# Performance work log

Measured on AMD Instinct MI355X. Metric: run time of the kernel, lower is better.

The kernel has to match this reference:

```python
"""Hybrid streaming encoder trunk: DEPTH layers, one inference step serving two request groups with shared weights.

Each layer (pre-RMSNorm, plain residual adds):
  1. parallel head-group mixer: one combined input projection D_MODEL -> [B_gate | C_gate | V | U];
     group A (short gated conv, 512 channels): yA = B_gate * causal_dwconv3(C_gate * V)
     group B (S5 diagonal SSM, 32 groups x 16 channels, one 64-dim complex state per group):
        h_t = Abar h_{t-1} + Bbar u_t (lax.associative_scan), y = Re(C h) + D u, y = gelu(y) * sigmoid(gelu(y) W_glu)
     per-group RMSNorm, concat [yA | yB], one output projection.
  2. memory cross-attention (4 heads, head dim 256) into 256 memory tokens (K/V from RMSNorm(mem)).
  3. squared-ReLU MLP (hidden 4*D_MODEL).
Final RMSNorm.

Inputs:
  x_prompt (BATCH, SEQ, D_MODEL), x_sample (DEC_BATCH, DEC_SEQ, D_MODEL), mem_prompt (BATCH, 256, D_MODEL)
  state_conv   (DEPTH, DEC_BATCH, 2, 512)           last 2 conv-input rows (C_gate*V)
  state_ssm_re (DEPTH, DEC_BATCH, 32, 64)           real part of S5 state
  state_ssm_im (DEPTH, DEC_BATCH, 32, 64)           imaginary part of S5 state
  cache_mem_k  (DEPTH, DEC_BATCH, 256, 4, 256)      memory keys
  cache_mem_v  (DEPTH, DEC_BATCH, 256, 4, 256)      memory values
  followed by the per-layer stacked weights.
Output tuple:
  (y_prompt (BATCH, SEQ, D_MODEL),
   y_sample (DEC_BATCH, DEC_SEQ, D_MODEL),
   new_conv_prompt   (DEPTH, BATCH, 2, 512),
   new_ssm_re_prompt (DEPTH, BATCH, 32, 64),
   new_ssm_im_prompt (DEPTH, BATCH, 32, 64),
   new_mem_k_prompt  (DEPTH, BATCH, 256, 4, 256),
   new_mem_v_prompt  (DEPTH, BATCH, 256, 4, 256),
   new_conv_sample   (DEPTH, DEC_BATCH, 2, 512),
   new_ssm_re_sample (DEPTH, DEC_BATCH, 32, 64),
   new_ssm_im_sample (DEPTH, DEC_BATCH, 32, 64))
"""
import math
import jax, jax.numpy as jnp
from jax import lax

D_MODEL = 1024
BATCH = 32
SEQ = 2048
DEPTH = 2
DEC_BATCH = 16
DEC_SEQ = 64

MIX_WIDTH = D_MODEL
CONV_CH = MIX_WIDTH // 2
SSM_WIDTH = MIX_WIDTH - CONV_CH
CONV_K = 3
SSM_GROUP = 16
SSM_GROUPS = SSM_WIDTH // SSM_GROUP
SSM_STATE = 64
IN_PROJ_WIDTH = 3 * CONV_CH + SSM_WIDTH
N_MEM = 256
MEM_HEADS = 4
MEM_HEAD_DIM = D_MODEL // MEM_HEADS
D_FF = 4 * D_MODEL
EPS = 1e-6
DT_MIN = 1e-3
DT_MAX = 1e-1
A_RE_MAX = -1e-4


def _rmsnorm(x, g):
    x32 = x.astype(jnp.float32)
    inv = lax.rsqrt(jnp.mean(x32 * x32, axis=-1, keepdims=True) + EPS)
    return (x32 * inv * g.astype(jnp.float32)).astype(x.dtype)


def _short_conv(b_gate, c_gate, v, conv_state, conv_w):
    xin = c_gate * v
    s = xin.shape[1]
    xp = jnp.concatenate([conv_state.astype(xin.dtype), xin], axis=1)
    out = conv_w[0] * xp[:, 0:s]
    for k in range(1, CONV_K):
        out = out + conv_w[k] * xp[:, k:k + s]
    return b_gate * out, xp[:, -(CONV_K - 1):]


def _lin_combine(e1, e2):
    a1, b1 = e1
    a2, b2 = e2
    return (a1 * a2, a2 * b1 + b2)


def _s5(u, h0_re, h0_im, a_re, a_im, log_dt, b_re, b_im, c_re, c_im, d_skip, w_glu):
    f32 = jnp.float32
    bsz, s, _ = u.shape
    u32 = u.astype(f32).reshape(bsz, s, SSM_GROUPS, SSM_GROUP)
    lam = lax.complex(jnp.minimum(a_re.astype(f32), A_RE_MAX), a_im.astype(f32))
    dt = jnp.exp(log_dt.astype(f32))[:, None]
    a_bar = jnp.exp(lam * dt)
    b_mat = lax.complex(b_re.astype(f32), b_im.astype(f32))
    b_bar = ((a_bar - 1.0) / lam)[:, :, None] * b_mat
    bu = jnp.einsum('bsgh,gph->bsgp', u32.astype(jnp.complex64), b_bar)
    h0 = lax.complex(h0_re.astype(f32), h0_im.astype(f32))
    bu = bu.at[:, 0].add(a_bar * h0)
    a_el = jnp.broadcast_to(a_bar, (1, s) + a_bar.shape)
    _, h = lax.associative_scan(_lin_combine, (a_el, bu), axis=1)
    c_mat = lax.complex(c_re.astype(f32), c_im.astype(f32))
    y = jnp.real(jnp.einsum('bsgp,ghp->bsgh', h, c_mat)) + d_skip.astype(f32).reshape(SSM_GROUPS, SSM_GROUP) * u32
    y = jax.nn.gelu(y.reshape(bsz, s, SSM_WIDTH))
    y = y * jax.nn.sigmoid(y @ w_glu.astype(f32))
    h_last = h[:, -1]
    return (y.astype(u.dtype), jnp.real(h_last).astype(h0_re.dtype), jnp.imag(h_last).astype(h0_re.dtype))


def _mem_kv(mem, g_mem, w_k, w_v):
    b, m, _ = mem.shape
    mn = _rmsnorm(mem, g_mem)
    k = (mn @ w_k).reshape(b, m, MEM_HEADS, MEM_HEAD_DIM)
    v = (mn @ w_v).reshape(b, m, MEM_HEADS, MEM_HEAD_DIM)
    return k, v


def _mem_attend(xn, mem_k, mem_v, w_q, w_o):
    b, s, _ = xn.shape
    q = (xn @ w_q).reshape(b, s, MEM_HEADS, MEM_HEAD_DIM)
    scores = jnp.einsum('bshd,bmhd->bhsm', q, mem_k).astype(jnp.float32) / math.sqrt(MEM_HEAD_DIM)
    probs = jax.nn.softmax(scores, axis=-1).astype(xn.dtype)
    o = jnp.einsum('bhsm,bmhd->bshd', probs, mem_v).reshape(b, s, D_MODEL)
    return o @ w_o


def _layer(x, mem_k, mem_v, conv_state, h_re, h_im,
           g_mix, w_in, conv_w, a_re, a_im, log_dt, b_re, b_im, c_re, c_im, d_skip, w_glu,
           g_grp_a, g_grp_b, w_out, g_xattn, w_q, w_o, g_mlp, w_up, w_down):
    xn = _rmsnorm(x, g_mix)
    proj = xn @ w_in
    b_gate, c_gate, v, u = jnp.split(proj, [CONV_CH, 2 * CONV_CH, 3 * CONV_CH], axis=-1)
    y_a, new_conv = _short_conv(b_gate, c_gate, v, conv_state, conv_w)
    y_b, new_re, new_im = _s5(u, h_re, h_im, a_re, a_im, log_dt, b_re, b_im, c_re, c_im, d_skip, w_glu)
    y = jnp.concatenate([_rmsnorm(y_a, g_grp_a), _rmsnorm(y_b, g_grp_b)], axis=-1)
    x = x + y @ w_out
    x = x + _mem_attend(_rmsnorm(x, g_xattn), mem_k, mem_v, w_q, w_o)
    hdn = jnp.square(jax.nn.relu(_rmsnorm(x, g_mlp) @ w_up))
    x = x + hdn @ w_down
    return x, new_conv, new_re, new_im


def setup_inputs(seed: int = 0) -> dict:
    key = jax.random.key(seed)
    ks = jax.random.split(key, 40)
    f32 = jnp.float32

    def nrm(k, shape, fan_in):
        return jax.random.normal(k, shape, f32) * fan_in ** -0.5

    def gain(k, shape):
        return 1.0 + 0.02 * jax.random.normal(k, shape, f32)

    L, G, P, H = DEPTH, SSM_GROUPS, SSM_STATE, SSM_GROUP
    a_im_base = jnp.pi * jnp.arange(P, dtype=f32)
    return {
        "x_prompt": jax.random.normal(ks[0], (BATCH, SEQ, D_MODEL), f32),
        "x_sample": jax.random.normal(ks[1], (DEC_BATCH, DEC_SEQ, D_MODEL), f32),
        "mem_prompt": jax.random.normal(ks[2], (BATCH, N_MEM, D_MODEL), f32),
        "state_conv": jax.random.normal(ks[3], (L, DEC_BATCH, CONV_K - 1, CONV_CH), f32),
        "state_ssm_re": 0.5 * jax.random.normal(ks[4], (L, DEC_BATCH, G, P), f32),
        "state_ssm_im": 0.5 * jax.random.normal(ks[5], (L, DEC_BATCH, G, P), f32),
        "cache_mem_k": jax.random.normal(ks[6], (L, DEC_BATCH, N_MEM, MEM_HEADS, MEM_HEAD_DIM), f32),
        "cache_mem_v": jax.random.normal(ks[7], (L, DEC_BATCH, N_MEM, MEM_HEADS, MEM_HEAD_DIM), f32),
        "g_mix": gain(ks[8], (L, D_MODEL)),
        "w_in": nrm(ks[9], (L, D_MODEL, IN_PROJ_WIDTH), D_MODEL),
        "conv_w": nrm(ks[10], (L, CONV_K, CONV_CH), CONV_K),
        "ssm_a_re": -0.5 + 0.01 * jax.random.normal(ks[11], (L, G, P), f32),
        "ssm_a_im": a_im_base + 0.01 * jax.random.normal(ks[12], (L, G, P), f32),
        "ssm_log_dt": jax.random.uniform(ks[13], (L, G), f32, math.log(DT_MIN), math.log(DT_MAX)),
        "ssm_b_re": nrm(ks[14], (L, G, P, H), 2 * H),
        "ssm_b_im": nrm(ks[15], (L, G, P, H), 2 * H),
        "ssm_c_re": nrm(ks[16], (L, G, H, P), 2 * P),
        "ssm_c_im": nrm(ks[17], (L, G, H, P), 2 * P),
        "ssm_d": jax.random.normal(ks[18], (L, SSM_WIDTH), f32),
        "w_glu": nrm(ks[19], (L, SSM_WIDTH, SSM_WIDTH), SSM_WIDTH),
        "g_grp_a": gain(ks[20], (L, CONV_CH)),
        "g_grp_b": gain(ks[21], (L, SSM_WIDTH)),
        "w_out": nrm(ks[22], (L, MIX_WIDTH, D_MODEL), MIX_WIDTH),
        "g_xattn": gain(ks[23], (L, D_MODEL)),
        "g_mem": gain(ks[24], (L, D_MODEL)),
        "w_q": nrm(ks[25], (L, D_MODEL, D_MODEL), D_MODEL),
        "w_k": nrm(ks[26], (L, D_MODEL, D_MODEL), D_MODEL),
        "w_v": nrm(ks[27], (L, D_MODEL, D_MODEL), D_MODEL),
        "w_o": nrm(ks[28], (L, D_MODEL, D_MODEL), D_MODEL),
        "g_mlp": gain(ks[29], (L, D_MODEL)),
        "w_up": nrm(ks[30], (L, D_MODEL, D_FF), D_MODEL),
        "w_down": nrm(ks[31], (L, D_FF, D_MODEL), D_FF),
        "g_final": gain(ks[32], (D_MODEL,)),
    }


def reference(x_prompt, x_sample, mem_prompt, state_conv, state_ssm_re, state_ssm_im,
              cache_mem_k, cache_mem_v,
              g_mix, w_in, conv_w, ssm_a_re, ssm_a_im, ssm_log_dt, ssm_b_re, ssm_b_im,
              ssm_c_re, ssm_c_im, ssm_d, w_glu, g_grp_a, g_grp_b, w_out,
              g_xattn, g_mem, w_q, w_k, w_v, w_o, g_mlp, w_up, w_down, g_final):
    bp = x_prompt.shape[0]
    xp = x_prompt
    xs = x_sample
    conv_p, re_p, im_p, mk_p, mv_p = [], [], [], [], []
    conv_s, re_s, im_s = [], [], []
    zero_conv = jnp.zeros((bp, CONV_K - 1, CONV_CH), x_prompt.dtype)
    zero_h = jnp.zeros((bp, SSM_GROUPS, SSM_STATE), x_prompt.dtype)
    for l in range(DEPTH):
        lw = (g_mix[l], w_in[l], conv_w[l], ssm_a_re[l], ssm_a_im[l], ssm_log_dt[l],
              ssm_b_re[l], ssm_b_im[l], ssm_c_re[l], ssm_c_im[l], ssm_d[l], w_glu[l],
              g_grp_a[l], g_grp_b[l], w_out[l], g_xattn[l], w_q[l], w_o[l],
              g_mlp[l], w_up[l], w_down[l])
        mk, mv = _mem_kv(mem_prompt, g_mem[l], w_k[l], w_v[l])
        xp, c_new, r_new, i_new = _layer(xp, mk, mv, zero_conv, zero_h, zero_h, *lw)
        conv_p.append(c_new)
        re_p.append(r_new)
        im_p.append(i_new)
        mk_p.append(mk)
        mv_p.append(mv)
        xs, c_new, r_new, i_new = _layer(xs, cache_mem_k[l], cache_mem_v[l], state_conv[l],
                                         state_ssm_re[l], state_ssm_im[l], *lw)
        conv_s.append(c_new)
        re_s.append(r_new)
        im_s.append(i_new)
    y_prompt = _rmsnorm(xp, g_final)
    y_sample = _rmsnorm(xs, g_final)
    return (y_prompt, y_sample,
            jnp.stack(conv_p), jnp.stack(re_p), jnp.stack(im_p), jnp.stack(mk_p), jnp.stack(mv_p),
            jnp.stack(conv_s), jnp.stack(re_s), jnp.stack(im_s))
```

## Files before the change

kernel.hip:

```cpp
#include <hip/hip_runtime.h>
#include <hip/hip_cooperative_groups.h>
#include <cstdio>
#include <cstdint>
namespace cg = cooperative_groups;
#define NO_SMALL 1
#ifndef REP_PREP
#define REP_PREP 1
#endif
#ifndef REP_SCAN
#define REP_SCAN 1
#endif
#ifndef REP_ATTN
#define REP_ATTN 1
#endif
#ifndef REP_UP
#define REP_UP 1
#endif

#define LAS __attribute__((address_space(3)))
#define GAS __attribute__((address_space(1)))
typedef unsigned short bf16_t;
typedef short bf16x8 __attribute__((ext_vector_type(8)));
typedef short bf16x4 __attribute__((ext_vector_type(4)));
typedef float f32x2 __attribute__((ext_vector_type(2)));
// ... 7 lines not shown
constexpr int NMEM = 256, TM = NB * NMEM, TMS = NDB * NMEM;
constexpr int DFF = 4096, CH = 512;
constexpr float EPS = 1e-6f;
constexpr size_t O_YP = 0, O_YS = O_YP + (size_t)TP * D, O_CONVP = O_YS + (size_t)TS * D, O_REP = O_CONVP + (size_t)DEPTH * NB * 2 * CH,
                 O_IMP = O_REP + (size_t)DEPTH * NB * 32 * 64, O_MKP = O_IMP + (size_t)DEPTH * NB * 32 * 64, O_MVP = O_MKP + (size_t)DEPTH * TM * D,
                 O_CONVS = O_MVP + (size_t)DEPTH * TM * D, O_RES = O_CONVS + (size_t)DEPTH * NDB * 2 * CH, O_IMS = O_RES + (size_t)DEPTH * NDB * 32 * 64,
                 O_END = O_IMS + (size_t)DEPTH * NDB * 32 * 64;
constexpr size_t MiB = 1u << 20;
constexpr size_t WS_SS = 0;
constexpr size_t WS_W = 4 * MiB, W_LAYER = 31 * MiB;
constexpr size_t W_IN = 0, W_GLU = 4 * MiB, W_OUT = 4 * MiB + MiB / 2, W_Q = 6 * MiB + MiB / 2, W_KV = 8 * MiB + MiB / 2, W_O = 12 * MiB + MiB / 2,
                 W_UP = 14 * MiB + MiB / 2, W_DOWN = 22 * MiB + MiB / 2;
constexpr size_t WS_XB = 66 * MiB;
constexpr size_t WS_MNB = 196 * MiB;
constexpr size_t WS_KB = 212 * MiB;
constexpr size_t WS_VT = 244 * MiB;
constexpr size_t WS_KC = 276 * MiB;
constexpr size_t WS_VTC = 292 * MiB;
constexpr size_t WS_BIG = 308 * MiB;
constexpr size_t SZ_T512 = (size_t)T * 512 * 2;
constexpr size_t WS_BG = WS_BIG, WS_XIN = WS_BG + SZ_T512, WS_U = WS_XIN + SZ_T512, WS_YG = WS_U + SZ_T512, WS_YCAT = WS_YG + SZ_T512;
constexpr size_t WS_Q = WS_BG, WS_O = WS_U, WS_HDN = WS_BIG;
constexpr size_t WS_SMALL = WS_BIG + (size_t)T * DFF * 2;
constexpr size_t WS_END = WS_SMALL + 4 * MiB;
constexpr int SM_ARE = 0, SM_AIM = 4096, SM_LOGDT = 8192, SM_BRE = 8256, SM_BIM = SM_BRE + 65536, SM_CRE = SM_BIM + 65536, SM_CIM = SM_CRE + 65536, SM_SD = SM_CIM + 65536,
              SM_CONVW = SM_SD + 1024, SM_SCONV = SM_CONVW + 3072, SM_SRE = SM_SCONV + 32768, SM_SIM = SM_SRE + 65536, SM_GFIN = SM_SIM + 65536, SM_END = SM_GFIN + 1024;
static_assert(WS_YCAT + 2 * SZ_T512 <= WS_END, "ws map");

constexpr int LDS_BYTES = 256 * 528 + 1024;

template <class Tp> __device__ __forceinline__ Tp* as_global(Tp* p) {
#if defined(__HIP_DEVICE_COMPILE__)
    __builtin_assume(!__builtin_amdgcn_is_shared((const __attribute__((address_space(0))) void*)p) && !__builtin_amdgcn_is_private((const __attribute__((address_space(0))) void*)p));
#endif
    return p;
}
__device__ __forceinline__ unsigned cvt_pk_bf16(float lo, float hi) { unsigned r; asm volatile("v_cvt_pk_bf16_f32 %0, %1, %2" : "=v"(r) : "v"(lo), "v"(hi)); return r; }
__device__ __forceinline__ float bf_lo(unsigned w) { return __uint_as_float(w << 16); }
__device__ __forceinline__ float bf_hi(unsigned w) { return __uint_as_float(w & 0xffff0000u); }
__device__ __forceinline__ float wave_sum(float v) {
#pragma unroll
    for (int o = 1; o < 64; o <<= 1) v += __shfl_xor(v, o);
    return v;
}
#define LDS_WAIT() asm volatile("s_waitcnt lgkmcnt(0)" ::: "memory")

namespace pg8 {
constexpr int BM = 256, BK = 64, HALF = 128, HTB = HALF * BK * 2, STAGE_BYTES = 8 * HTB, NXCD = 8, WGM = 8;
__host__ __device__ __forceinline__ int lds_byte(int r, int c) { const int st = (r >> 4) * 2 + (c >> 5), rr = r & 15, cc = c & 31, ob = rr * 64 + cc * 2; return st * 1024 + (ob ^ (((ob >> 9) & 1) << 5)); }
__host__ __device__ __forceinline__ void stage_rc(int b, int& R, int& C) { const int st = b / 1024, sb = b % 1024, swz = sb ^ (((sb >> 9) & 1) << 5); R = (st >> 1) * 16 + swz / 64; C = (st & 1) * 32 + (swz % 64) / 2; }
__host__ __device__ __forceinline__ int perm32(int rho) { const int n = rho >> 4, i = rho & 15; return 8 * (i >> 2) + 4 * n + (i & 3); }

struct Unit { int pm, pn; };
struct Gemm { const bf16_t* A; const bf16_t* Bt; int M, N, K; };

struct StaticOrder {
    int nM, nN, nwg, G, c;
    __device__ void init(int M, int N, int G_, int c_) { nM = M / BM; nN = N / BM; nwg = nM * nN; G = G_; c = c_; }
    __device__ bool next(int i, Unit& u) const {
        const long L = (long)i * G + c; if (L >= nwg) return false;
        int wgid = (int)L; { const int q = nwg / NXCD, r = nwg % NXCD, xcd = wgid % NXCD, off = wgid / NXCD; wgid = (xcd < r ? xcd * (q + 1) : r * (q + 1) + (xcd - r) * q) + off; }
        const int nig = WGM * nN, gid = wgid / nig, fm = gid * WGM, gsz = (nM - fm) < WGM ? (nM - fm) : WGM;
        u.pm = fm + ((wgid % nig) % gsz); u.pn = (wgid % nig) / gsz; return true;
    }
};

template <class Epi, bool SP2>
__device__ __forceinline__ void gemm_phase(LAS unsigned char* lds, const Gemm g, const StaticOrder& S, const Epi& E) {
    int tid = threadIdx.x; asm volatile("" : "+v"(tid));
    const int wid = __builtin_amdgcn_readfirstlane(tid >> 6), lane = tid & 63, wr = wid >> 2, wc = wid & 3, fr = lane & 15, fq = lane >> 4;
    const int K = g.K, nt = K / BK;
    unsigned voffA[2], voffB[2];
#pragma unroll
    for (int i = 0; i < 2; ++i) { int R, C; stage_rc(tid * 16 + i * 8192, R, C); const int Rb = Epi::PERM ? ((R & ~31) + perm32(R & 31)) : R;
        voffA[i] = (unsigned)(R * K + C) * 2u; voffB[i] = (unsigned)(Rb * K + C) * 2u; }
    const size_t kstep = (size_t)(BK * 2);
    const size_t hstep = (size_t)HALF * K * 2;
    const size_t tstep = 2 * hstep;
    const unsigned ldsw = (unsigned)wid * 1024u;
    const int aoff = lds_byte(wr * 64 + fr, fq * 8), boff = lds_byte(wc * 32 + fr, fq * 8);
#define PG8_SA(b, h) (((b) * 2 + (h)) * HTB)
#define PG8_SB(b, h) ((4 + (b) * 2 + (h)) * HTB)
#define PG8_STAGE(bufoff, gbase, voff) do { _Pragma("unroll") for (int _i = 0; _i < 2; ++_i) \
        __builtin_amdgcn_global_load_lds((const unsigned*)((const char*)(gbase) + (voff)[_i]), (LAS unsigned*)(lds + (bufoff) + ldsw + _i * 8192), 16, 0, 0); } while (0)
#define PG8_LDA(dst, b, h) do { _Pragma("unroll") for (int m = 0; m < 4; ++m) _Pragma("unroll") for (int k = 0; k < 2; ++k) dst[m][k] = *(const LAS bf16x8*)(lds + PG8_SA(b, h) + aoff + m * 2048 + k * 1024); } while (0)
#define PG8_LDB(dst, b, h) do { _Pragma("unroll") for (int n = 0; n < 2; ++n) _Pragma("unroll") for (int k = 0; k < 2; ++k) dst[n][k] = *(const LAS bf16x8*)(lds + PG8_SB(b, h) + boff + n * 2048 + k * 1024); } while (0)
#define PG8_MMA(ai, bj, At, Bt) do { __builtin_amdgcn_s_setprio(1); _Pragma("unroll") for (int m = 0; m < 4; ++m) _Pragma("unroll") for (int n = 0; n < 2; ++n) _Pragma("unroll") for (int k = 0; k < 2; ++k) \
        acc[ai][bj][m][n] = __builtin_amdgcn_mfma_f32_16x16x32_bf16(Bt[n][k], At[m][k], acc[ai][bj][m][n], 0, 0, 0); __builtin_amdgcn_s_setprio(0); } while (0)
#define PG8_WAIT_V(n) asm volatile("s_waitcnt vmcnt(" #n ")" ::: "memory")
#define PG8_WAIT_L(n) asm volatile("s_waitcnt lgkmcnt(" #n ")" ::: "memory")
#define PG8_BAR __builtin_amdgcn_s_barrier()
#define PG8_SCHED __builtin_amdgcn_sched_barrier(0)
    Unit cur, nxt; int ui = 0;
    if (!S.next(0, cur)) return;
    f32x4 acc[2][2][4][2];
#pragma unroll
    for (int a = 0; a < 2; ++a)
#pragma unroll
        for (int b = 0; b < 2; ++b)
#pragma unroll
            for (int m = 0; m < 4; ++m)
#pragma unroll
                for (int n = 0; n < 2; ++n) acc[a][b][m][n] = (f32x4){0.f, 0.f, 0.f, 0.f};
    bf16x8 At[4][2], B0[2][2], B1[2][2];
    const char* cA = (const char*)g.A + (size_t)cur.pm * tstep; const char* cB = (const char*)g.Bt + (size_t)cur.pn * tstep;
    if constexpr (SP2) {
        PG8_STAGE(PG8_SB(0, 0), cB, voffB); PG8_STAGE(PG8_SB(0, 1), cB + hstep, voffB); PG8_STAGE(PG8_SA(0, 0), cA, voffA); PG8_STAGE(PG8_SA(0, 1), cA + hstep, voffA);
        if (wr == 1) PG8_BAR;
        PG8_WAIT_V(2); PG8_BAR;
        PG8_STAGE(PG8_SB(1, 0), cB + kstep, voffB); PG8_STAGE(PG8_SA(1, 0), cA + kstep, voffA); PG8_STAGE(PG8_SB(1, 1), cB + hstep + kstep, voffB);
        PG8_WAIT_V(6); PG8_BAR;
    } else {
        PG8_STAGE(PG8_SB(0, 0), cB, voffB); PG8_STAGE(PG8_SA(0, 0), cA, voffA); PG8_STAGE(PG8_SB(0, 1), cB + hstep, voffB); PG8_STAGE(PG8_SA(0, 1), cA + hstep, voffA);
        if (wr == 1) PG8_BAR;
        PG8_WAIT_V(4); PG8_BAR;
        PG8_STAGE(PG8_SB(1, 0), cB + kstep, voffB); PG8_STAGE(PG8_SA(1, 0), cA + kstep, voffA); PG8_STAGE(PG8_SB(1, 1), cB + hstep + kstep, voffB);
        PG8_WAIT_V(6); PG8_BAR;
    }
    for (;;) {
        const bool has_next = S.next(ui + 1, nxt);
        const char* nA = has_next ? (const char*)g.A + (size_t)nxt.pm * tstep : cA; const char* nB = has_next ? (const char*)g.Bt + (size_t)nxt.pn * tstep : cB;
        for (int t = 0; t < nt; t += 2) {
            const bool last = (t == nt - 2);
            const char* a1 = cA + (size_t)(t + 1) * kstep;
            const char* a2 = last ? nA : cA + (size_t)(t + 2) * kstep; const char* b2 = last ? nB : cB + (size_t)(t + 2) * kstep;
            const char* a3 = a2 + kstep; const char* b3 = b2 + kstep;
            if constexpr (Epi::MID) { if (t == (nt >> 1)) E.mid(acc, cur, wr, fr); }
            if constexpr (SP2) {
            PG8_LDB(B0, 0, 0); PG8_LDB(B1, 0, 1); PG8_SCHED; PG8_LDA(At, 0, 0); PG8_STAGE(PG8_SA(1, 1), a1 + hstep, voffA);
            PG8_WAIT_V(8); PG8_WAIT_L(0); PG8_BAR; PG8_MMA(0, 0, At, B0); PG8_MMA(0, 1, At, B1); PG8_BAR; PG8_SCHED;
            PG8_LDA(At, 0, 1); PG8_STAGE(PG8_SB(0, 0), b2, voffB); PG8_STAGE(PG8_SB(0, 1), b2 + hstep, voffB); PG8_STAGE(PG8_SA(0, 0), a2, voffA);
            PG8_WAIT_V(8); PG8_WAIT_L(0); PG8_BAR; PG8_MMA(1, 0, At, B0); PG8_MMA(1, 1, At, B1); PG8_BAR; PG8_SCHED;
            PG8_LDB(B0, 1, 0); PG8_LDB(B1, 1, 1); PG8_SCHED; PG8_LDA(At, 1, 0); PG8_STAGE(PG8_SA(0, 1), a2 + hstep, voffA);
            PG8_WAIT_V(8); PG8_WAIT_L(0); PG8_BAR; PG8_MMA(0, 0, At, B0); PG8_MMA(0, 1, At, B1); PG8_BAR; PG8_SCHED;
            PG8_LDA(At, 1, 1); PG8_STAGE(PG8_SB(1, 0), b3, voffB); PG8_STAGE(PG8_SB(1, 1), b3 + hstep, voffB); PG8_STAGE(PG8_SA(1, 0), a3, voffA);
            PG8_WAIT_V(8); PG8_WAIT_L(0); PG8_BAR; PG8_MMA(1, 0, At, B0); PG8_MMA(1, 1, At, B1); PG8_BAR; PG8_SCHED;
            } else {
            PG8_LDB(B0, 0, 0); PG8_SCHED; PG8_LDA(At, 0, 0); PG8_STAGE(PG8_SA(1, 1), a1 + hstep, voffA);
            PG8_WAIT_L(8); PG8_BAR; PG8_WAIT_L(0); PG8_MMA(0, 0, At, B0); PG8_BAR; PG8_SCHED;
            PG8_LDB(B1, 0, 1); PG8_STAGE(PG8_SB(0, 0), b2, voffB);
            PG8_BAR; PG8_WAIT_L(0); PG8_MMA(0, 1, At, B1); PG8_BAR;
            PG8_LDA(At, 0, 1); PG8_STAGE(PG8_SA(0, 0), a2, voffA);
            PG8_BAR; PG8_WAIT_L(0); PG8_MMA(1, 0, At, B0); PG8_BAR; PG8_SCHED;
            PG8_STAGE(PG8_SB(0, 1), b2 + hstep, voffB);
            PG8_WAIT_V(6); PG8_BAR; PG8_MMA(1, 1, At, B1); PG8_BAR;
            PG8_LDB(B0, 1, 0); PG8_SCHED; PG8_LDA(At, 1, 0); PG8_STAGE(PG8_SA(0, 1), a2 + hstep, voffA);
            PG8_WAIT_L(8); PG8_BAR; PG8_WAIT_L(0); PG8_MMA(0, 0, At, B0); PG8_BAR; PG8_SCHED;
            PG8_LDB(B1, 1, 1); PG8_STAGE(PG8_SB(1, 0), b3, voffB);
            PG8_BAR; PG8_WAIT_L(0); PG8_MMA(0, 1, At, B1); PG8_BAR;
            PG8_LDA(At, 1, 1); PG8_STAGE(PG8_SA(1, 0), a3, voffA);
            PG8_BAR; PG8_WAIT_L(0); PG8_MMA(1, 0, At, B0); PG8_BAR; PG8_SCHED;
            PG8_STAGE(PG8_SB(1, 1), b3 + hstep, voffB);
            PG8_WAIT_V(6); PG8_BAR; PG8_MMA(1, 1, At, B1); PG8_BAR;
            }
        }
        if (wr == 0) PG8_BAR;
        E(acc, cur, wr, wc, fr, fq);
        if (!has_next) break;
#pragma unroll
        for (int a = 0; a < 2; ++a)
#pragma unroll
            for (int b = 0; b < 2; ++b)
#pragma unroll
                for (int m = 0; m < 4; ++m)
#pragma unroll
                    for (int n = 0; n < 2; ++n) acc[a][b][m][n] = (f32x4){0.f, 0.f, 0.f, 0.f};
        cur = nxt; cA = nA; cB = nB; ++ui;
        if (wr == 1) PG8_BAR;
    }
    PG8_WAIT_V(0);
    PG8_BAR;
#undef PG8_SA
#undef PG8_SB
#undef PG8_STAGE
#undef PG8_LDA
// ... 265 lines not shown
#pragma unroll
            for (int f = 0; f < 2; ++f) acc[m][f] = (f32x4){0.f, 0.f, 0.f, 0.f};
        const int ng = K >> 7;
        bf16x8 A0[4], A1[4], B0[4], B1[4], C0[4], C1[4], D0[4], D1[4];
#define SG_LOAD(a0, a1, b0, b1, g) do { _Pragma("unroll") for (int j = 0; j < 4; ++j) { const size_t ko = (size_t)((g) * 4 + j) * 64; \
            a0[j] = *(const GAS bf16x8*)(pa + ko); a1[j] = *(const GAS bf16x8*)(pa + a16 + ko); b0[j] = *(const GAS bf16x8*)(pb0 + ko); b1[j] = *(const GAS bf16x8*)(pb1 + ko); } } while (0)
#define SG_MMA(a0, a1, b0, b1) do { _Pragma("unroll") for (int j = 0; j < 4; ++j) { \
            acc[0][0] = __builtin_amdgcn_mfma_f32_16x16x32_bf16(b0[j], a0[j], acc[0][0], 0, 0, 0); acc[0][1] = __builtin_amdgcn_mfma_f32_16x16x32_bf16(b1[j], a0[j], acc[0][1], 0, 0, 0); \
            acc[1][0] = __builtin_amdgcn_mfma_f32_16x16x32_bf16(b0[j], a1[j], acc[1][0], 0, 0, 0); acc[1][1] = __builtin_amdgcn_mfma_f32_16x16x32_bf16(b1[j], a1[j], acc[1][1], 0, 0, 0); } } while (0)
        SG_LOAD(A0, A1, B0, B1, 0);
        for (int g = 0; g < ng; g += 2) {
            if constexpr (Epi::MID) { if (g == (ng >> 1)) E.mid_small(acc, r0, fr); }
            SG_LOAD(C0, C1, D0, D1, g + 1);
            SG_MMA(A0, A1, B0, B1);
            if (g + 2 < ng) SG_LOAD(A0, A1, B0, B1, g + 2);
            SG_MMA(C0, C1, D0, D1);
        }
#undef SG_LOAD
#undef SG_MMA
        E.small(acc, r0, cb, fr, fq);
    }
}

struct Args { const float* in[33]; float* out; unsigned char* ws; };
enum { I_XP = 0, I_XS, I_MEM, I_SCONV, I_SRE, I_SIM, I_CK, I_CV, I_GMIX, I_WIN, I_CONVW, I_ARE, I_AIM, I_LOGDT, I_BRE, I_BIM, I_CRE, I_CIM, I_SD, I_WGLU,
       I_GA, I_GB, I_WOUT, I_GX, I_GMEM, I_WQ, I_WK, I_WV, I_WO, I_GMLP, I_WUP, I_WDOWN, I_GFIN };

typedef const float* const __attribute__((address_space(4)))* KTab;
__device__ __forceinline__ KTab ktab() { unsigned long long p = (unsigned long long)__builtin_amdgcn_kernarg_segment_ptr(); asm volatile("" : "+s"(p)); return (KTab)p; }
__device__ __forceinline__ float* ss_arr(unsigned char* ws, int idx) { return (float*)(ws + WS_SS) + (size_t)idx * T; }
__device__ __forceinline__ float* invmem_arr(unsigned char* ws) { return (float*)(ws + WS_SS) + (size_t)9 * T; }

__device__ __forceinline__ int inproj_src_col(int vc) {
    if (vc < 512 || vc >= 1536) return vc;
    const int q = (vc - 512) >> 8, r = (vc - 512) & 255;
    return r < 128 ? 512 + q * 128 + r : 1024 + q * 128 + (r - 128);
}
__device__ __forceinline__ void transpose_item(const float* W, int ldw, int srck0, int srcn0, const float* gain, float gscale, bf16_t* WT, int ldt, int dn0, int dk0, LAS float* scr, int lane) {
#pragma unroll 8
    for (int i = 0; i < 32; ++i) { const int kk = 2 * i + (lane >> 5); float v = ((const GAS float*)W)[(size_t)(srck0 + kk) * ldw + srcn0 + (lane & 31)];
        const float gsc = gain ? ((const GAS float*)gain)[kk] * gscale : gscale; scr[kk * 33 + (lane & 31)] = v * gsc; }
    LDS_WAIT();
    const int c = lane & 7;
#pragma unroll
    for (int j = 0; j < 4; ++j) { const int n = (lane >> 3) + 8 * j; const LAS float* s = scr + (8 * c) * 33 + n;
        u32x4 o; o.x = cvt_pk_bf16(s[0 * 33], s[1 * 33]); o.y = cvt_pk_bf16(s[2 * 33], s[3 * 33]); o.z = cvt_pk_bf16(s[4 * 33], s[5 * 33]); o.w = cvt_pk_bf16(s[6 * 33], s[7 * 33]);
// ... 368 lines not shown
}

constexpr bool USE_SP2 = true;
__global__ void __launch_bounds__(512, 2) hybrid_fwd(Args a) {
    extern __shared__ __attribute__((aligned(16))) unsigned char lds_raw[];
    LAS unsigned char* lds = (LAS unsigned char*)lds_raw;
    cg::grid_group grid = cg::this_grid();
    const int tid = threadIdx.x, lane = tid & 63, wave = __builtin_amdgcn_readfirstlane(tid >> 6);
    const int G = gridDim.x, bid = blockIdx.x;
    unsigned char* ws = as_global(a.ws);
    const int NGW = G * 8;

#ifndef NO_PREP
    for (int rep = 0; rep < REP_PREP; ++rep) { prep_phase(ws, lds, bid * 8 + wave, NGW, wave, lane); __syncthreads(); }
#endif
    grid.sync();

#define FRESH() unsigned char* wsp = ws; int ll = l, bb = bid, gg = G; asm volatile("" : "+s"(wsp), "+s"(ll), "+s"(bb), "+s"(gg)); wsp = as_global(wsp); float* outp = as_global(a.out); (void)outp; unsigned char* wl = wsp + WS_W + (size_t)ll * W_LAYER; (void)wl
#define SSA(k) ss_arr(wsp, 1 + 4 * ll + (k))
#pragma unroll 1
    for (int l = 0; l < DEPTH; ++l) {
        {
            FRESH();
            pg8::Gemm g{(const bf16_t*)(wsp + WS_XB), (const bf16_t*)(wl + W_IN), T, 2048, D}; pg8::StaticOrder S; S.init(T, 2048, gg, bb);
            EpiInProj E{(bf16_t*)(wsp + WS_BG), (bf16_t*)(wsp + WS_XIN), (bf16_t*)(wsp + WS_U), ll == 0 ? ss_arr(wsp, 0) : ss_arr(wsp, 4), outp + O_CONVP + (size_t)ll * NB * 2 * CH, outp + O_CONVS + (size_t)ll * NDB * 2 * CH};
#ifndef NO_GEMM
            pg8::gemm_phase<EpiInProj, USE_SP2>(lds, g, S, E);
#endif
#ifndef NO_SMALL
            small_gemm(g.A, g.Bt, 2048, D, E, bb >= (gg >> 1) ? bb - (gg >> 1) : -1, gg >> 1);
#endif
        }
        {
            FRESH();
            pg8::Gemm g{(const bf16_t*)(wsp + WS_MNB), (const bf16_t*)(wl + W_KV), TM, 2048, D}; pg8::StaticOrder S; S.init(TM, 2048, gg, bb);
            EpiKV E{outp + O_MKP + (size_t)ll * TM * D, outp + O_MVP + (size_t)ll * TM * D, (bf16_t*)(wsp + WS_KB) + (size_t)ll * TM * D, invmem_arr(wsp)};
#ifndef NO_GEMM
            pg8::gemm_phase<EpiKV, USE_SP2>(lds, g, S, E);
#endif
        }
        {
            FRESH();
            pg8::Gemm g{(const bf16_t*)(wl + W_KV) + (size_t)D * D, (const bf16_t*)(wsp + WS_MNB), D, TM, D}; pg8::StaticOrder S; S.init(D, TM, gg, (bb + gg - (32 % gg)) % gg);
            EpiVT E{(bf16_t*)(wsp + WS_VT) + (size_t)ll * D * TM, invmem_arr(wsp)};
#ifndef NO_GEMM
            pg8::gemm_phase<EpiVT, USE_SP2>(lds, g, S, E);
#endif
        }
        grid.sync();
        {
            FRESH();
            int tid2 = threadIdx.x; asm volatile("" : "+v"(tid2)); const int lane2 = tid2 & 63;
            const int w = wave * gg + bb; const int NGW2 = gg * 8;
            for (int rep = 0; rep < REP_SCAN; ++rep) {
#ifndef NO_SCAN
            for (int it = w; it < NB * 32 + NDB * 32; it += NGW2) scan_item(wsp, outp, ll, it, lds + wave * SCAN_LDS_WAVE, lane2);
#endif
#ifndef NO_CONV
            for (int run = NGW2 - 1 - w; run < T / 64; run += NGW2) conv_run(wsp, ll, run, lane2);
#endif
            }
        }
        grid.sync();
        {
            FRESH();
            pg8::Gemm g{(const bf16_t*)(wsp + WS_YG), (const bf16_t*)(wl + W_GLU), T, CH, CH}; pg8::StaticOrder S; S.init(T, CH, gg, bb);
            EpiGLU E{(const bf16_t*)(wsp + WS_YG), (bf16_t*)(wsp + WS_YCAT), SSA(0)};
#ifndef NO_GEMM
            pg8::gemm_phase<EpiGLU, USE_SP2>(lds, g, S, E);
#endif
#ifndef NO_SMALL
            small_gemm(g.A, g.Bt, CH, CH, E, bb, gg);
#endif
        }
        grid.sync();
        {
            FRESH();
            pg8::Gemm g{(const bf16_t*)(wsp + WS_YCAT), (const bf16_t*)(wl + W_OUT), T, D, D}; pg8::StaticOrder S; S.init(T, D, gg, bb);
            EpiRes<true> E{(bf16_t*)(wsp + WS_XB), SSA(1), SSA(0)};
#ifndef NO_GEMM
            pg8::gemm_phase<EpiRes<true>, USE_SP2>(lds, g, S, E);
#endif
#ifndef NO_SMALL
            small_gemm(g.A, g.Bt, D, D, E, bb, gg);
#endif
        }
        grid.sync();
        {
            FRESH();
            pg8::Gemm g{(const bf16_t*)(wsp + WS_XB), (const bf16_t*)(wl + W_Q), T, D, D}; pg8::StaticOrder S; S.init(T, D, gg, bb);
            EpiScale<0> E{(bf16_t*)(wsp + WS_Q), D, SSA(1)};
#ifndef NO_GEMM
            pg8::gemm_phase<EpiScale<0>, USE_SP2>(lds, g, S, E);
#endif
#ifndef NO_SMALL
            small_gemm(g.A, g.Bt, D, D, E, bb, gg);
#endif
        }
        grid.sync();
        {
            FRESH();
#ifndef NO_ATTN
            for (int rep = 0; rep < REP_ATTN; ++rep) attn_phase(wsp, ll, lds, gg, bb);
#endif
        }
        grid.sync();
        {
            FRESH();
            pg8::Gemm g{(const bf16_t*)(wsp + WS_O), (const bf16_t*)(wl + W_O), T, D, D}; pg8::StaticOrder S; S.init(T, D, gg, bb);
            EpiRes<false> E{(bf16_t*)(wsp + WS_XB), SSA(2), nullptr};
#ifndef NO_GEMM
            pg8::gemm_phase<EpiRes<false>, USE_SP2>(lds, g, S, E);
#endif
#ifndef NO_SMALL
            small_gemm(g.A, g.Bt, D, D, E, bb, gg);
#endif
        }
        grid.sync();
        {
            FRESH();
            pg8::Gemm g{(const bf16_t*)(wsp + WS_XB), (const bf16_t*)(wl + W_UP), T, DFF, D}; pg8::StaticOrder S; S.init(T, DFF, gg, bb);
            EpiScale<1> E{(bf16_t*)(wsp + WS_HDN), DFF, SSA(2)};
#ifndef NO_GEMM
            for (int rep = 0; rep < REP_UP; ++rep) pg8::gemm_phase<EpiScale<1>, USE_SP2>(lds, g, S, E);
#endif
#ifndef NO_SMALL
            small_gemm(g.A, g.Bt, DFF, D, E, bb, gg);
#endif
        }
        grid.sync();
        {
            FRESH();
            pg8::Gemm g{(const bf16_t*)(wsp + WS_HDN), (const bf16_t*)(wl + W_DOWN), T, D, DFF}; pg8::StaticOrder S; S.init(T, D, gg, bb);
            EpiRes<false> E{(bf16_t*)(wsp + WS_XB), SSA(3), nullptr};
#ifndef NO_GEMM
            pg8::gemm_phase<EpiRes<false>, USE_SP2>(lds, g, S, E);
#endif
#ifndef NO_SMALL
            small_gemm(g.A, g.Bt, D, DFF, E, bb, gg);
#endif
        }
        grid.sync();
    }
    {
        int tid3 = threadIdx.x; asm volatile("" : "+v"(tid3)); const int lane = tid3 & 63;
        const bf16_t* XB = (const bf16_t*)(ws + WS_XB); const float* ssf = ss_arr(ws, 1 + 4 + 3); const GAS float* gf = (const GAS float*)(ws + WS_SMALL) + SM_GFIN;
        f32x4 gv[4];
#pragma unroll
        for (int j = 0; j < 4; ++j) gv[j] = *(const GAS f32x4*)(gf + 256 * j + 4 * lane);
        for (int m0 = (bid * 8 + wave) * 4; m0 < T; m0 += NGW * 4) {
            u32x2 wv[4][4]; float inv[4];
#pragma unroll
            for (int r = 0; r < 4; ++r) { const GAS u32x2* xr = (const GAS u32x2*)(XB + (size_t)(m0 + r) * D) + lane;
#pragma unroll
                for (int j = 0; j < 4; ++j) wv[r][j] = xr[64 * j];
                inv[r] = rsqrtf(((const GAS float*)ssf)[m0 + r] * (1.0f / D) + EPS); }
#pragma unroll
            for (int r = 0; r < 4; ++r) { GAS f32x4* o = (GAS f32x4*)(a.out + (size_t)(m0 + r) * D) + lane;
#pragma unroll
                for (int j = 0; j < 4; ++j) { const u32x2 w = wv[r][j]; o[64 * j] = (f32x4){bf_lo(w.x), bf_hi(w.x), bf_lo(w.y), bf_hi(w.y)} * inv[r] * gv[j]; } }
        }
    }
}
// ... 21 lines not shown
```

Before: 5.270 ms.

## Split-K the sample-group down projection with fp32 partial slabs and reduce pass

The MLP down projection is split: prompt rows keep the normal tiled GEMM, while the small sample-group rows run as a 4-way split-K GEMM. Each split writes fp32 partial tiles into a new scratch region, and after a grid sync a reduction pass sums them, adds the residual, writes bf16 and records row sum-of-squares for the next norm. The GEMM core gains separate A/B leading dimensions and a per-unit K offset so it can serve both layouts. The aim is more parallel work for the small tail that would otherwise leave most workgroups idle, at the cost of an extra grid sync, scratch traffic and a separate reduction phase.

```diff
diff --git a/kernel.hip b/kernel.hip
--- a/kernel.hip
+++ b/kernel.hip
@@ -53,7 +53,8 @@
 constexpr size_t WS_BG = WS_BIG, WS_XIN = WS_BG + SZ_T512, WS_U = WS_XIN + SZ_T512, WS_YG = WS_U + SZ_T512, WS_YCAT = WS_YG + SZ_T512;
 constexpr size_t WS_Q = WS_BG, WS_O = WS_U, WS_HDN = WS_BIG;
 constexpr size_t WS_SMALL = WS_BIG + (size_t)T * DFF * 2;
-constexpr size_t WS_END = WS_SMALL + 4 * MiB;
+constexpr size_t WS_SCR = WS_SMALL + 4 * MiB;
+constexpr size_t WS_END = WS_SCR + 16 * MiB;
 constexpr int SM_ARE = 0, SM_AIM = 4096, SM_LOGDT = 8192, SM_BRE = 8256, SM_BIM = SM_BRE + 65536, SM_CRE = SM_BIM + 65536, SM_CIM = SM_CRE + 65536, SM_SD = SM_CIM + 65536,
               SM_CONVW = SM_SD + 1024, SM_SCONV = SM_CONVW + 3072, SM_SRE = SM_SCONV + 32768, SM_SIM = SM_SRE + 65536, SM_GFIN = SM_SIM + 65536, SM_END = SM_GFIN + 1024;
 static_assert(WS_YCAT + 2 * SZ_T512 <= WS_END, "ws map");
@@ -82,8 +83,8 @@
 __host__ __device__ __forceinline__ void stage_rc(int b, int& R, int& C) { const int st = b / 1024, sb = b % 1024, swz = sb ^ (((sb >> 9) & 1) << 5); R = (st >> 1) * 16 + swz / 64; C = (st & 1) * 32 + (swz % 64) / 2; }
 __host__ __device__ __forceinline__ int perm32(int rho) { const int n = rho >> 4, i = rho & 15; return 8 * (i >> 2) + 4 * n + (i & 3); }
 
-struct Unit { int pm, pn; };
-struct Gemm { const bf16_t* A; const bf16_t* Bt; int M, N, K; };
+struct Unit { int pm, pn, ko; };
+struct Gemm { const bf16_t* A; const bf16_t* Bt; int M, N, K, lda, ldb; };
 
 struct StaticOrder {
     int nM, nN, nwg, G, c;
@@ -92,22 +93,30 @@
         const long L = (long)i * G + c; if (L >= nwg) return false;
         int wgid = (int)L; { const int q = nwg / NXCD, r = nwg % NXCD, xcd = wgid % NXCD, off = wgid / NXCD; wgid = (xcd < r ? xcd * (q + 1) : r * (q + 1) + (xcd - r) * q) + off; }
         const int nig = WGM * nN, gid = wgid / nig, fm = gid * WGM, gsz = (nM - fm) < WGM ? (nM - fm) : WGM;
-        u.pm = fm + ((wgid % nig) % gsz); u.pn = (wgid % nig) / gsz; return true;
+        u.pm = fm + ((wgid % nig) % gsz); u.pn = (wgid % nig) / gsz; u.ko = 0; return true;
     }
 };
-
-template <class Epi, bool SP2>
-__device__ __forceinline__ void gemm_phase(LAS unsigned char* lds, const Gemm g, const StaticOrder& S, const Epi& E) {
+struct KSplitOrder {
+    int nN, nS, nwg, G, c, kslice_bytes;
+    __device__ void init(int M, int N, int nS_, int kslice, int G_, int c_) { nN = N / BM; nS = nS_; nwg = (M / BM) * nN * nS; G = G_; c = c_; kslice_bytes = kslice * 2; }
+    __device__ bool next(int i, Unit& u) const {
+        const long L = (long)i * G + c; if (L >= nwg) return false;
+        const int l = (int)L, sidx = l % nS, t = l / nS; u.pn = t % nN; u.pm = t / nN; u.ko = sidx * kslice_bytes; return true;
+    }
+};
+
+template <class Epi, bool SP2, class Sched>
+__device__ __forceinline__ void gemm_phase(LAS unsigned char* lds, const Gemm g, const Sched& S, const Epi& E) {
     int tid = threadIdx.x; asm volatile("" : "+v"(tid));
     const int wid = __builtin_amdgcn_readfirstlane(tid >> 6), lane = tid & 63, wr = wid >> 2, wc = wid & 3, fr = lane & 15, fq = lane >> 4;
     const int K = g.K, nt = K / BK;
     unsigned voffA[2], voffB[2];
 #pragma unroll
     for (int i = 0; i < 2; ++i) { int R, C; stage_rc(tid * 16 + i * 8192, R, C); const int Rb = Epi::PERM ? ((R & ~31) + perm32(R & 31)) : R;
-        voffA[i] = (unsigned)(R * K + C) * 2u; voffB[i] = (unsigned)(Rb * K + C) * 2u; }
+        voffA[i] = (unsigned)(R * g.lda + C) * 2u; voffB[i] = (unsigned)(Rb * g.ldb + C) * 2u; }
     const size_t kstep = (size_t)(BK * 2);
-    const size_t hstep = (size_t)HALF * K * 2;
-    const size_t tstep = 2 * hstep;
+    const size_t hstep = (size_t)HALF * g.lda * 2, hstepB = (size_t)HALF * g.ldb * 2;
+    const size_t tstep = 2 * hstep, tstepB = 2 * hstepB;
     const unsigned ldsw = (unsigned)wid * 1024u;
     const int aoff = lds_byte(wr * 64 + fr, fq * 8), boff = lds_byte(wc * 32 + fr, fq * 8);
 #define PG8_SA(b, h) (((b) * 2 + (h)) * HTB)
@@ -134,23 +143,23 @@
 #pragma unroll
                 for (int n = 0; n < 2; ++n) acc[a][b][m][n] = (f32x4){0.f, 0.f, 0.f, 0.f};
     bf16x8 At[4][2], B0[2][2], B1[2][2];
-    const char* cA = (const char*)g.A + (size_t)cur.pm * tstep; const char* cB = (const char*)g.Bt + (size_t)cur.pn * tstep;
+    const char* cA = (const char*)g.A + (size_t)cur.pm * tstep + cur.ko; const char* cB = (const char*)g.Bt + (size_t)cur.pn * tstepB + cur.ko;
     if constexpr (SP2) {
-        PG8_STAGE(PG8_SB(0, 0), cB, voffB); PG8_STAGE(PG8_SB(0, 1), cB + hstep, voffB); PG8_STAGE(PG8_SA(0, 0), cA, voffA); PG8_STAGE(PG8_SA(0, 1), cA + hstep, voffA);
+        PG8_STAGE(PG8_SB(0, 0), cB, voffB); PG8_STAGE(PG8_SB(0, 1), cB + hstepB, voffB); PG8_STAGE(PG8_SA(0, 0), cA, voffA); PG8_STAGE(PG8_SA(0, 1), cA + hstep, voffA);
         if (wr == 1) PG8_BAR;
         PG8_WAIT_V(2); PG8_BAR;
-        PG8_STAGE(PG8_SB(1, 0), cB + kstep, voffB); PG8_STAGE(PG8_SA(1, 0), cA + kstep, voffA); PG8_STAGE(PG8_SB(1, 1), cB + hstep + kstep, voffB);
+        PG8_STAGE(PG8_SB(1, 0), cB + kstep, voffB); PG8_STAGE(PG8_SA(1, 0), cA + kstep, voffA); PG8_STAGE(PG8_SB(1, 1), cB + hstepB + kstep, voffB);
         PG8_WAIT_V(6); PG8_BAR;
     } else {
-        PG8_STAGE(PG8_SB(0, 0), cB, voffB); PG8_STAGE(PG8_SA(0, 0), cA, voffA); PG8_STAGE(PG8_SB(0, 1), cB + hstep, voffB); PG8_STAGE(PG8_SA(0, 1), cA + hstep, voffA);
+        PG8_STAGE(PG8_SB(0, 0), cB, voffB); PG8_STAGE(PG8_SA(0, 0), cA, voffA); PG8_STAGE(PG8_SB(0, 1), cB + hstepB, voffB); PG8_STAGE(PG8_SA(0, 1), cA + hstep, voffA);
         if (wr == 1) PG8_BAR;
         PG8_WAIT_V(4); PG8_BAR;
-        PG8_STAGE(PG8_SB(1, 0), cB + kstep, voffB); PG8_STAGE(PG8_SA(1, 0), cA + kstep, voffA); PG8_STAGE(PG8_SB(1, 1), cB + hstep + kstep, voffB);
+        PG8_STAGE(PG8_SB(1, 0), cB + kstep, voffB); PG8_STAGE(PG8_SA(1, 0), cA + kstep, voffA); PG8_STAGE(PG8_SB(1, 1), cB + hstepB + kstep, voffB);
         PG8_WAIT_V(6); PG8_BAR;
     }
     for (;;) {
         const bool has_next = S.next(ui + 1, nxt);
-        const char* nA = has_next ? (const char*)g.A + (size_t)nxt.pm * tstep : cA; const char* nB = has_next ? (const char*)g.Bt + (size_t)nxt.pn * tstep : cB;
+        const char* nA = has_next ? (const char*)g.A + (size_t)nxt.pm * tstep + nxt.ko : cA; const char* nB = has_next ? (const char*)g.Bt + (size_t)nxt.pn * tstepB + nxt.ko : cB;
         for (int t = 0; t < nt; t += 2) {
             const bool last = (t == nt - 2);
             const char* a1 = cA + (size_t)(t + 1) * kstep;
@@ -160,11 +169,11 @@
             if constexpr (SP2) {
             PG8_LDB(B0, 0, 0); PG8_LDB(B1, 0, 1); PG8_SCHED; PG8_LDA(At, 0, 0); PG8_STAGE(PG8_SA(1, 1), a1 + hstep, voffA);
             PG8_WAIT_V(8); PG8_WAIT_L(0); PG8_BAR; PG8_MMA(0, 0, At, B0); PG8_MMA(0, 1, At, B1); PG8_BAR; PG8_SCHED;
-            PG8_LDA(At, 0, 1); PG8_STAGE(PG8_SB(0, 0), b2, voffB); PG8_STAGE(PG8_SB(0, 1), b2 + hstep, voffB); PG8_STAGE(PG8_SA(0, 0), a2, voffA);
+            PG8_LDA(At, 0, 1); PG8_STAGE(PG8_SB(0, 0), b2, voffB); PG8_STAGE(PG8_SB(0, 1), b2 + hstepB, voffB); PG8_STAGE(PG8_SA(0, 0), a2, voffA);
             PG8_WAIT_V(8); PG8_WAIT_L(0); PG8_BAR; PG8_MMA(1, 0, At, B0); PG8_MMA(1, 1, At, B1); PG8_BAR; PG8_SCHED;
             PG8_LDB(B0, 1, 0); PG8_LDB(B1, 1, 1); PG8_SCHED; PG8_LDA(At, 1, 0); PG8_STAGE(PG8_SA(0, 1), a2 + hstep, voffA);
             PG8_WAIT_V(8); PG8_WAIT_L(0); PG8_BAR; PG8_MMA(0, 0, At, B0); PG8_MMA(0, 1, At, B1); PG8_BAR; PG8_SCHED;
-            PG8_LDA(At, 1, 1); PG8_STAGE(PG8_SB(1, 0), b3, voffB); PG8_STAGE(PG8_SB(1, 1), b3 + hstep, voffB); PG8_STAGE(PG8_SA(1, 0), a3, voffA);
+            PG8_LDA(At, 1, 1); PG8_STAGE(PG8_SB(1, 0), b3, voffB); PG8_STAGE(PG8_SB(1, 1), b3 + hstepB, voffB); PG8_STAGE(PG8_SA(1, 0), a3, voffA);
             PG8_WAIT_V(8); PG8_WAIT_L(0); PG8_BAR; PG8_MMA(1, 0, At, B0); PG8_MMA(1, 1, At, B1); PG8_BAR; PG8_SCHED;
             } else {
             PG8_LDB(B0, 0, 0); PG8_SCHED; PG8_LDA(At, 0, 0); PG8_STAGE(PG8_SA(1, 1), a1 + hstep, voffA);
@@ -173,7 +182,7 @@
             PG8_BAR; PG8_WAIT_L(0); PG8_MMA(0, 1, At, B1); PG8_BAR;
             PG8_LDA(At, 0, 1); PG8_STAGE(PG8_SA(0, 0), a2, voffA);
             PG8_BAR; PG8_WAIT_L(0); PG8_MMA(1, 0, At, B0); PG8_BAR; PG8_SCHED;
-            PG8_STAGE(PG8_SB(0, 1), b2 + hstep, voffB);
+            PG8_STAGE(PG8_SB(0, 1), b2 + hstepB, voffB);
             PG8_WAIT_V(6); PG8_BAR; PG8_MMA(1, 1, At, B1); PG8_BAR;
             PG8_LDB(B0, 1, 0); PG8_SCHED; PG8_LDA(At, 1, 0); PG8_STAGE(PG8_SA(0, 1), a2 + hstep, voffA);
             PG8_WAIT_L(8); PG8_BAR; PG8_WAIT_L(0); PG8_MMA(0, 0, At, B0); PG8_BAR; PG8_SCHED;
@@ -181,7 +190,7 @@
             PG8_BAR; PG8_WAIT_L(0); PG8_MMA(0, 1, At, B1); PG8_BAR;
             PG8_LDA(At, 1, 1); PG8_STAGE(PG8_SA(1, 0), a3, voffA);
             PG8_BAR; PG8_WAIT_L(0); PG8_MMA(1, 0, At, B0); PG8_BAR; PG8_SCHED;
-            PG8_STAGE(PG8_SB(1, 1), b3 + hstep, voffB);
+            PG8_STAGE(PG8_SB(1, 1), b3 + hstepB, voffB);
             PG8_WAIT_V(6); PG8_BAR; PG8_MMA(1, 1, At, B1); PG8_BAR;
             }
         }
@@ -493,6 +502,24 @@
     }
 }
 
+struct EpiAtomic {
+    static constexpr bool PERM = false, MID = false;
+    float* SCR;
+    __device__ __forceinline__ void operator()(const Acc& acc, const Unit& u, int wr, int wc, int fr, int fq) const {
+        const int row0 = u.pm * 256 + wr * 64 + fr, col0 = u.pn * 256 + wc * 32 + 4 * fq;
+        float* slab = SCR + (size_t)(u.ko >> 11) * TS * D;
+#pragma unroll
+        for (int ai = 0; ai < 2; ++ai)
+#pragma unroll
+            for (int m = 0; m < 4; ++m) {
+                float* rp = slab + (size_t)(row0 + ai * 128 + m * 16) * D + col0;
+#pragma unroll
+                for (int bj = 0; bj < 2; ++bj)
+#pragma unroll
+                    for (int n = 0; n < 2; ++n) *(GAS f32x4*)(rp + bj * 128 + n * 16) = acc[ai][bj][m][n];
+            }
+    }
+};
 struct Args { const float* in[33]; float* out; unsigned char* ws; };
 enum { I_XP = 0, I_XS, I_MEM, I_SCONV, I_SRE, I_SIM, I_CK, I_CV, I_GMIX, I_WIN, I_CONVW, I_ARE, I_AIM, I_LOGDT, I_BRE, I_BIM, I_CRE, I_CIM, I_SD, I_WGLU,
        I_GA, I_GB, I_WOUT, I_GX, I_GMEM, I_WQ, I_WK, I_WV, I_WO, I_GMLP, I_WUP, I_WDOWN, I_GFIN };
@@ -907,10 +934,10 @@
     for (int l = 0; l < DEPTH; ++l) {
         {
             FRESH();
-            pg8::Gemm g{(const bf16_t*)(wsp + WS_XB), (const bf16_t*)(wl + W_IN), T, 2048, D}; pg8::StaticOrder S; S.init(T, 2048, gg, bb);
+            pg8::Gemm g{(const bf16_t*)(wsp + WS_XB), (const bf16_t*)(wl + W_IN), T, 2048, D, D, D}; pg8::StaticOrder S; S.init(T, 2048, gg, bb);
             EpiInProj E{(bf16_t*)(wsp + WS_BG), (bf16_t*)(wsp + WS_XIN), (bf16_t*)(wsp + WS_U), ll == 0 ? ss_arr(wsp, 0) : ss_arr(wsp, 4), outp + O_CONVP + (size_t)ll * NB * 2 * CH, outp + O_CONVS + (size_t)ll * NDB * 2 * CH};
 #ifndef NO_GEMM
-            pg8::gemm_phase<EpiInProj, USE_SP2>(lds, g, S, E);
+            pg8::gemm_phase<EpiInProj, USE_SP2, pg8::StaticOrder>(lds, g, S, E);
 #endif
 #ifndef NO_SMALL
             small_gemm(g.A, g.Bt, 2048, D, E, bb >= (gg >> 1) ? bb - (gg >> 1) : -1, gg >> 1);
@@ -918,18 +945,18 @@
         }
         {
             FRESH();
-            pg8::Gemm g{(const bf16_t*)(wsp + WS_MNB), (const bf16_t*)(wl + W_KV), TM, 2048, D}; pg8::StaticOrder S; S.init(TM, 2048, gg, bb);
+            pg8::Gemm g{(const bf16_t*)(wsp + WS_MNB), (const bf16_t*)(wl + W_KV), TM, 2048, D, D, D}; pg8::StaticOrder S; S.init(TM, 2048, gg, bb);
             EpiKV E{outp + O_MKP + (size_t)ll * TM * D, outp + O_MVP + (size_t)ll * TM * D, (bf16_t*)(wsp + WS_KB) + (size_t)ll * TM * D, invmem_arr(wsp)};
 #ifndef NO_GEMM
-            pg8::gemm_phase<EpiKV, USE_SP2>(lds, g, S, E);
-#endif
-        }
-        {
-            FRESH();
-            pg8::Gemm g{(const bf16_t*)(wl + W_KV) + (size_t)D * D, (const bf16_t*)(wsp + WS_MNB), D, TM, D}; pg8::StaticOrder S; S.init(D, TM, gg, (bb + gg - (32 % gg)) % gg);
+            pg8::gemm_phase<EpiKV, USE_SP2, pg8::StaticOrder>(lds, g, S, E);
+#endif
+        }
+        {
+            FRESH();
+            pg8::Gemm g{(const bf16_t*)(wl + W_KV) + (size_t)D * D, (const bf16_t*)(wsp + WS_MNB), D, TM, D, D, D}; pg8::StaticOrder S; S.init(D, TM, gg, (bb + gg - (32 % gg)) % gg);
             EpiVT E{(bf16_t*)(wsp + WS_VT) + (size_t)ll * D * TM, invmem_arr(wsp)};
 #ifndef NO_GEMM
-            pg8::gemm_phase<EpiVT, USE_SP2>(lds, g, S, E);
+            pg8::gemm_phase<EpiVT, USE_SP2, pg8::StaticOrder>(lds, g, S, E);
 #endif
         }
         grid.sync();
@@ -949,10 +976,10 @@
         grid.sync();
         {
             FRESH();
-            pg8::Gemm g{(const bf16_t*)(wsp + WS_YG), (const bf16_t*)(wl + W_GLU), T, CH, CH}; pg8::StaticOrder S; S.init(T, CH, gg, bb);
+            pg8::Gemm g{(const bf16_t*)(wsp + WS_YG), (const bf16_t*)(wl + W_GLU), T, CH, CH, CH, CH}; pg8::StaticOrder S; S.init(T, CH, gg, bb);
             EpiGLU E{(const bf16_t*)(wsp + WS_YG), (bf16_t*)(wsp + WS_YCAT), SSA(0)};
 #ifndef NO_GEMM
-            pg8::gemm_phase<EpiGLU, USE_SP2>(lds, g, S, E);
+            pg8::gemm_phase<EpiGLU, USE_SP2, pg8::StaticOrder>(lds, g, S, E);
 #endif
 #ifndef NO_SMALL
             small_gemm(g.A, g.Bt, CH, CH, E, bb, gg);
@@ -961,10 +988,10 @@
         grid.sync();
         {
             FRESH();
-            pg8::Gemm g{(const bf16_t*)(wsp + WS_YCAT), (const bf16_t*)(wl + W_OUT), T, D, D}; pg8::StaticOrder S; S.init(T, D, gg, bb);
+            pg8::Gemm g{(const bf16_t*)(wsp + WS_YCAT), (const bf16_t*)(wl + W_OUT), T, D, D, D, D}; pg8::StaticOrder S; S.init(T, D, gg, bb);
             EpiRes<true> E{(bf16_t*)(wsp + WS_XB), SSA(1), SSA(0)};
 #ifndef NO_GEMM
-            pg8::gemm_phase<EpiRes<true>, USE_SP2>(lds, g, S, E);
+            pg8::gemm_phase<EpiRes<true>, USE_SP2, pg8::StaticOrder>(lds, g, S, E);
 #endif
 #ifndef NO_SMALL
             small_gemm(g.A, g.Bt, D, D, E, bb, gg);
@@ -973,10 +1000,10 @@
         grid.sync();
         {
             FRESH();
-            pg8::Gemm g{(const bf16_t*)(wsp + WS_XB), (const bf16_t*)(wl + W_Q), T, D, D}; pg8::StaticOrder S; S.init(T, D, gg, bb);
+            pg8::Gemm g{(const bf16_t*)(wsp + WS_XB), (const bf16_t*)(wl + W_Q), T, D, D, D, D}; pg8::StaticOrder S; S.init(T, D, gg, bb);
             EpiScale<0> E{(bf16_t*)(wsp + WS_Q), D, SSA(1)};
 #ifndef NO_GEMM
-            pg8::gemm_phase<EpiScale<0>, USE_SP2>(lds, g, S, E);
+            pg8::gemm_phase<EpiScale<0>, USE_SP2, pg8::StaticOrder>(lds, g, S, E);
 #endif
 #ifndef NO_SMALL
             small_gemm(g.A, g.Bt, D, D, E, bb, gg);
@@ -992,10 +1019,10 @@
         grid.sync();
         {
             FRESH();
-            pg8::Gemm g{(const bf16_t*)(wsp + WS_O), (const bf16_t*)(wl + W_O), T, D, D}; pg8::StaticOrder S; S.init(T, D, gg, bb);
+            pg8::Gemm g{(const bf16_t*)(wsp + WS_O), (const bf16_t*)(wl + W_O), T, D, D, D, D}; pg8::StaticOrder S; S.init(T, D, gg, bb);
             EpiRes<false> E{(bf16_t*)(wsp + WS_XB), SSA(2), nullptr};
 #ifndef NO_GEMM
-            pg8::gemm_phase<EpiRes<false>, USE_SP2>(lds, g, S, E);
+            pg8::gemm_phase<EpiRes<false>, USE_SP2, pg8::StaticOrder>(lds, g, S, E);
 #endif
 #ifndef NO_SMALL
             small_gemm(g.A, g.Bt, D, D, E, bb, gg);
@@ -1004,10 +1031,10 @@
         grid.sync();
         {
             FRESH();
-            pg8::Gemm g{(const bf16_t*)(wsp + WS_XB), (const bf16_t*)(wl + W_UP), T, DFF, D}; pg8::StaticOrder S; S.init(T, DFF, gg, bb);
+            pg8::Gemm g{(const bf16_t*)(wsp + WS_XB), (const bf16_t*)(wl + W_UP), T, DFF, D, D, D}; pg8::StaticOrder S; S.init(T, DFF, gg, bb);
             EpiScale<1> E{(bf16_t*)(wsp + WS_HDN), DFF, SSA(2)};
 #ifndef NO_GEMM
-            for (int rep = 0; rep < REP_UP; ++rep) pg8::gemm_phase<EpiScale<1>, USE_SP2>(lds, g, S, E);
+            for (int rep = 0; rep < REP_UP; ++rep) pg8::gemm_phase<EpiScale<1>, USE_SP2, pg8::StaticOrder>(lds, g, S, E);
 #endif
 #ifndef NO_SMALL
             small_gemm(g.A, g.Bt, DFF, D, E, bb, gg);
@@ -1016,14 +1043,36 @@
         grid.sync();
         {
             FRESH();
-            pg8::Gemm g{(const bf16_t*)(wsp + WS_HDN), (const bf16_t*)(wl + W_DOWN), T, D, DFF}; pg8::StaticOrder S; S.init(T, D, gg, bb);
+            pg8::Gemm g{(const bf16_t*)(wsp + WS_HDN), (const bf16_t*)(wl + W_DOWN), TP, D, DFF, DFF, DFF}; pg8::StaticOrder S; S.init(TP, D, gg, bb);
             EpiRes<false> E{(bf16_t*)(wsp + WS_XB), SSA(3), nullptr};
-#ifndef NO_GEMM
-            pg8::gemm_phase<EpiRes<false>, USE_SP2>(lds, g, S, E);
-#endif
-#ifndef NO_SMALL
-            small_gemm(g.A, g.Bt, D, DFF, E, bb, gg);
-#endif
+#if !defined(NO_GEMM)
+            pg8::gemm_phase<EpiRes<false>, USE_SP2, pg8::StaticOrder>(lds, g, S, E);
+#endif
+        }
+        {
+            FRESH();
+            pg8::Gemm g{(const bf16_t*)(wsp + WS_HDN) + (size_t)TP * DFF, (const bf16_t*)(wl + W_DOWN), TS, D, D, DFF, DFF}; pg8::KSplitOrder S; S.init(TS, D, 4, D, gg, bb);
+            EpiAtomic E{(float*)(wsp + WS_SCR)};
+#if !defined(NO_GEMM)
+            pg8::gemm_phase<EpiAtomic, USE_SP2, pg8::KSplitOrder>(lds, g, S, E);
+#endif
+        }
+        grid.sync();
+        {
+            FRESH();
+            int tid4 = threadIdx.x; asm volatile("" : "+v"(tid4)); const int lane4 = tid4 & 63;
+            GAS float* scr = (GAS float*)(wsp + WS_SCR); GAS float* ss3 = (GAS float*)SSA(3);
+            for (int r = bb * 8 + wave; r < TS; r += gg * 8) {
+                GAS f32x4* sp = (GAS f32x4*)(scr + (size_t)r * D) + lane4; GAS u32x2* xp = (GAS u32x2*)((bf16_t*)(wsp + WS_XB) + (size_t)(TP + r) * D) + lane4;
+                float ssum = 0.f;
+#pragma unroll
+                for (int j = 0; j < 4; ++j) { const f32x4 d = (sp[64 * j] + sp[64 * j + (size_t)TS * D / 4]) + (sp[64 * j + 2 * ((size_t)TS * D / 4)] + sp[64 * j + 3 * ((size_t)TS * D / 4)]); const u32x2 w = xp[64 * j];
+                    const f32x4 x = (f32x4){bf_lo(w.x), bf_hi(w.x), bf_lo(w.y), bf_hi(w.y)} + d;
+                    ssum += (x[0] * x[0] + x[1] * x[1]) + (x[2] * x[2] + x[3] * x[3]);
+                    u32x2 o; o.x = cvt_pk_bf16(x[0], x[1]); o.y = cvt_pk_bf16(x[2], x[3]); xp[64 * j] = o; }
+                ssum = wave_sum(ssum);
+                if (lane4 == 0) ss3[TP + r] = ssum;
+            }
         }
         grid.sync();
     }
```

New measurement: 5.212 ms. No clear change (-1.1%).
